# Kernel tuning notes

Measured on AMD Instinct MI355X. Metric: run time of the kernel, lower is better.

Reference implementation:

```python
import math
import jax, jax.numpy as jnp
from jax import lax
import numpy as np

D_MODEL = 2048
BATCH = 4
SEQ = 4096
DEPTH = 2

MIX_WIDTH = D_MODEL
HEAD_DIM = 128
ROPE_DIM = HEAD_DIM // 4
ROPE_THETA = 500000.0
EPS = 1e-6

MOBA_HEADS = 4
MOBA_WIDTH = MOBA_HEADS * HEAD_DIM
MOBA_BLOCK = 256
MOBA_TOPK = 3
MOBA_Q_CHUNK = 32

NSA_HEADS = 4
NSA_WIDTH = NSA_HEADS * HEAD_DIM
NSA_KV_WIDTH = HEAD_DIM
NSA_CMP_LEN = 32
NSA_CMP_STRIDE = 16
NSA_SEL_BLOCK = 64
NSA_SEL_TOPN = 16
NSA_WINDOW = 512
NSA_Q_CHUNK = 64

S5_WIDTH = 1024
S5_GROUP = 16
S5_GROUPS = S5_WIDTH // S5_GROUP
S5_STATE = 64

IN_SPLITS = (MOBA_WIDTH, MOBA_WIDTH, MOBA_WIDTH, MOBA_WIDTH,
             NSA_WIDTH,
             NSA_KV_WIDTH, NSA_KV_WIDTH, NSA_KV_WIDTH, NSA_KV_WIDTH,
             NSA_KV_WIDTH, NSA_KV_WIDTH,
             NSA_HEADS * 3, NSA_WIDTH,
             S5_WIDTH, S5_WIDTH)
IN_WIDTH = 4 * MOBA_WIDTH + 2 * NSA_WIDTH + 6 * NSA_KV_WIDTH + NSA_HEADS * 3 + 2 * S5_WIDTH


def rms_norm(x, w):
    xf = x.astype(jnp.float32)
    y = xf * lax.rsqrt(jnp.mean(xf * xf, axis=-1, keepdims=True) + EPS)
    return (y * w.astype(jnp.float32)).astype(x.dtype)


def rope_tables(pos):
    inv = ROPE_THETA ** (-jnp.arange(0, ROPE_DIM, 2, dtype=jnp.float32) / ROPE_DIM)
    ang = pos.astype(jnp.float32)[:, None] * inv[None, :]
    return jnp.cos(ang), jnp.sin(ang)


def apply_rope(x, cos, sin):
    half = ROPE_DIM // 2
    x1, x2, xp = x[..., :half], x[..., half:ROPE_DIM], x[..., ROPE_DIM:]
    c, s = cos.astype(x.dtype), sin.astype(x.dtype)
    return jnp.concatenate([x1 * c - x2 * s, x2 * c + x1 * s, xp], axis=-1)


def moba_attention(q, k, v):
    b, h, s, dh = q.shape
    nb = -(-s // MOBA_BLOCK)
    pad = nb * MOBA_BLOCK - s
    kp = jnp.pad(k, ((0, 0), (0, 0), (0, pad), (0, 0)))
    vp = jnp.pad(v, ((0, 0), (0, 0), (0, pad), (0, 0)))
    kb = kp.reshape(b, h, nb, MOBA_BLOCK, dh)
    vb = vp.reshape(b, h, nb, MOBA_BLOCK, dh)
    k_mean = jnp.mean(kb.astype(jnp.float32), axis=3)
    topk = min(MOBA_TOPK, nb)
    n_sel = topk * MOBA_BLOCK
    scale = dh ** -0.5
    bi = jnp.arange(b)[:, None, None, None]
    hi = jnp.arange(h)[None, :, None, None]
    blk = jnp.arange(nb)

    def chunk(c):
        start = c * MOBA_Q_CHUNK
        t = start + jnp.arange(MOBA_Q_CHUNK)
        own = start // MOBA_BLOCK
        qc = lax.dynamic_slice_in_dim(q, start, MOBA_Q_CHUNK, axis=2)
        gate = jnp.einsum('bhqd,bhnd->bhqn', qc.astype(jnp.float32), k_mean)
        gate = jnp.where(blk < own, gate, -jnp.inf)
        _, idx = lax.top_k(gate, topk)
        keep = idx < own
        k_sel = kb[bi, hi, idx]
        v_sel = vb[bi, hi, idx]
        s_sel = jnp.einsum('bhqd,bhqnkd->bhqnk', qc, k_sel).astype(jnp.float32) * scale
        s_sel = jnp.where(keep[..., None], s_sel, -jnp.inf).reshape(b, h, MOBA_Q_CHUNK, n_sel)
        k_own = lax.dynamic_slice_in_dim(kp, own * MOBA_BLOCK, MOBA_BLOCK, axis=2)
        v_own = lax.dynamic_slice_in_dim(vp, own * MOBA_BLOCK, MOBA_BLOCK, axis=2)
        s_own = jnp.einsum('bhqd,bhkd->bhqk', qc, k_own).astype(jnp.float32) * scale
        kpos = own * MOBA_BLOCK + jnp.arange(MOBA_BLOCK)
        s_own = jnp.where(kpos[None, :] <= t[:, None], s_own, -jnp.inf)
        p = jax.nn.softmax(jnp.concatenate([s_sel, s_own], axis=-1), axis=-1).astype(v.dtype)
        p_sel = p[..., :n_sel].reshape(b, h, MOBA_Q_CHUNK, topk, MOBA_BLOCK)
        return (jnp.einsum('bhqnk,bhqnkd->bhqd', p_sel, v_sel)
                + jnp.einsum('bhqk,bhkd->bhqd', p[..., n_sel:], v_own))

    out = lax.map(chunk, jnp.arange(s // MOBA_Q_CHUNK))
    return out.transpose(1, 2, 0, 3, 4).reshape(b, h, s, dh)


def nsa_attention(q, kc_tok, vc_tok, ks, vs, kw, vw, gates, kc_norm, pe_k, pe_v,
                  ck_w1, ck_w2, cv_w1, cv_w2):
    b, h, s, dh = q.shape
    scale = dh ** -0.5
    t_all = jnp.arange(s)
    n_cmp = (s - NSA_CMP_LEN) // NSA_CMP_STRIDE + 1
    tok = np.arange(n_cmp)[:, None] * NSA_CMP_STRIDE + np.arange(NSA_CMP_LEN)[None, :]
    end = tok[:, -1]

    def compress(x_tok, pe, w1, w2):
        blocks = (x_tok[:, tok] + pe).reshape(b, n_cmp, NSA_CMP_LEN * dh)
        return jax.nn.gelu(blocks @ w1) @ w2

    k_cmp = compress(kc_tok, pe_k, ck_w1, ck_w2)
    v_cmp = compress(vc_tok, pe_v, cv_w1, cv_w2)
    cos_c, sin_c = rope_tables(jnp.asarray(end, jnp.float32))
    k_cmp = apply_rope(rms_norm(k_cmp, kc_norm), cos_c, sin_c)
    valid = jnp.asarray(end)[None, :] <= t_all[:, None]
    s_cmp = jnp.einsum('bhsd,bnd->bhsn', q, k_cmp).astype(jnp.float32) * scale
    p_cmp = jax.nn.softmax(jnp.where(valid, s_cmp, jnp.float32(-1e30)), axis=-1)
    p_cmp = jnp.where(valid, p_cmp, 0.0)
    o_cmp = jnp.einsum('bhsn,bnd->bhsd', p_cmp.astype(v_cmp.dtype), v_cmp)
    n_sel = s // NSA_SEL_BLOCK
    ci = np.arange(n_cmp)[:, None] * NSA_CMP_STRIDE
    sj = np.arange(n_sel)[None, :] * NSA_SEL_BLOCK
    overlap = ((ci < sj + NSA_SEL_BLOCK) & (ci + NSA_CMP_LEN > sj)).astype(np.float32)
    imp = jnp.einsum('bhsn,nj->bsj', p_cmp, jnp.asarray(overlap))
    n_top = min(NSA_SEL_TOPN, n_sel)
    ks_b = ks.reshape(b, n_sel, NSA_SEL_BLOCK, dh)
    vs_b = vs.reshape(b, n_sel, NSA_SEL_BLOCK, dh)
    kw_pad = jnp.pad(kw, ((0, 0), (NSA_WINDOW, 0), (0, 0)))
    vw_pad = jnp.pad(vw, ((0, 0), (NSA_WINDOW, 0), (0, 0)))
    bi = jnp.arange(b)[:, None, None]
    sel_ids = jnp.arange(n_sel)[None, :]

    def chunk(c):
        start = c * NSA_Q_CHUNK
        t = start + jnp.arange(NSA_Q_CHUNK)
        qc = lax.dynamic_slice_in_dim(q, start, NSA_Q_CHUNK, axis=2)
        cur = (t // NSA_SEL_BLOCK)[:, None]
        score = lax.dynamic_slice_in_dim(imp, start, NSA_Q_CHUNK, axis=1)
        score = jnp.where(sel_ids <= cur, score, -jnp.inf)
        forced = (sel_ids == 0) | (sel_ids == cur) | (sel_ids == cur - 1)
        score = jnp.where(forced, jnp.inf, score)
        _, idx = lax.top_k(score, n_top)
        kpos = idx[..., None] * NSA_SEL_BLOCK + jnp.arange(NSA_SEL_BLOCK)
        smask = kpos <= t[None, :, None, None]
        k_g = ks_b[bi, idx]
        v_g = vs_b[bi, idx]
        s_sel = jnp.einsum('bhqd,bqnkd->bhqnk', qc, k_g).astype(jnp.float32) * scale
        s_sel = jnp.where(smask[:, None], s_sel, -jnp.inf).reshape(b, h, NSA_Q_CHUNK, n_top * NSA_SEL_BLOCK)
        p_sel = jax.nn.softmax(s_sel, axis=-1).astype(vs.dtype).reshape(b, h, NSA_Q_CHUNK, n_top, NSA_SEL_BLOCK)
        o_sel = jnp.einsum('bhqnk,bqnkd->bhqd', p_sel, v_g)
        k_win = lax.dynamic_slice_in_dim(kw_pad, start, NSA_WINDOW + NSA_Q_CHUNK, axis=1)
        v_win = lax.dynamic_slice_in_dim(vw_pad, start, NSA_WINDOW + NSA_Q_CHUNK, axis=1)
        wpos = start - NSA_WINDOW + jnp.arange(NSA_WINDOW + NSA_Q_CHUNK)
        wmask = ((wpos[None, :] <= t[:, None]) & (wpos[None, :] > t[:, None] - NSA_WINDOW)
                 & (wpos[None, :] >= 0))
        s_win = jnp.einsum('bhqd,bkd->bhqk', qc, k_win).astype(jnp.float32) * scale
        p_win = jax.nn.softmax(jnp.where(wmask, s_win, -jnp.inf), axis=-1).astype(vw.dtype)
        o_win = jnp.einsum('bhqk,bkd->bhqd', p_win, v_win)
        return o_sel, o_win

    o_sel, o_win = lax.map(chunk, jnp.arange(s // NSA_Q_CHUNK))
    o_sel = o_sel.transpose(1, 2, 0, 3, 4).reshape(b, h, s, dh)
    o_win = o_win.transpose(1, 2, 0, 3, 4).reshape(b, h, s, dh)
    g = gates.astype(q.dtype)
    return g[..., 0:1] * o_cmp + g[..., 1:2] * o_sel + g[..., 2:3] * o_win


def _complex_affine_combine(e1, e2):
    a1r, a1i, b1r, b1i = e1
    a2r, a2i, b2r, b2i = e2
    return (a2r * a1r - a2i * a1i,
            a2r * a1i + a2i * a1r,
            a2r * b1r - a2i * b1i + b2r,
            a2r * b1i + a2i * b1r + b2i)


def s5_ssm(u, a_re, a_im, b_re, b_im, c_re, c_im, d, log_dt):
    bsz, s, _ = u.shape
    uf = u.astype(jnp.float32)
    ug = uf.reshape(bsz, s, S5_GROUPS, S5_GROUP)
    dt = jnp.exp(log_dt.astype(jnp.float32))[:, None]
    ar, ai = a_re.astype(jnp.float32), a_im.astype(jnp.float32)
    mag = jnp.exp(dt * ar)
    ang = dt * ai
    abar_r, abar_i = mag * jnp.cos(ang), mag * jnp.sin(ang)
    nr, ni = abar_r - 1.0, abar_i
    den = ar * ar + ai * ai
    fr = (nr * ar + ni * ai) / den
    fi = (ni * ar - nr * ai) / den
    br, bim = b_re.astype(jnp.float32), b_im.astype(jnp.float32)
    bbar_r = fr[..., None] * br - fi[..., None] * bim
    bbar_i = fr[..., None] * bim + fi[..., None] * br
    bu_r = jnp.einsum('bsgc,gpc->sbgp', ug, bbar_r)
    bu_i = jnp.einsum('bsgc,gpc->sbgp', ug, bbar_i)
    a_r = jnp.broadcast_to(abar_r, (s, 1, S5_GROUPS, S5_STATE))
    a_i = jnp.broadcast_to(abar_i, (s, 1, S5_GROUPS, S5_STATE))
    _, _, x_r, x_i = lax.associative_scan(_complex_affine_combine, (a_r, a_i, bu_r, bu_i), axis=0)
    y = (jnp.einsum('sbgp,gcp->bsgc', x_r, c_re.astype(jnp.float32))
         - jnp.einsum('sbgp,gcp->bsgc', x_i, c_im.astype(jnp.float32)))
    y = y.reshape(bsz, s, S5_WIDTH) + d.astype(jnp.float32) * uf
    return y.astype(u.dtype)


def hybrid_layer(x, norm_w, w_in, w_out, moba_q_norm, moba_k_norm, nsa_q_norm, nsa_kc_norm,
                 nsa_ks_norm, nsa_kw_norm, nsa_pe_k, nsa_pe_v, nsa_cmp_k_w1, nsa_cmp_k_w2,
                 nsa_cmp_v_w1, nsa_cmp_v_w2, s5_a_re, s5_a_im, s5_b_re, s5_b_im, s5_c_re, s5_c_im,
# ... rest of the reference not shown
```

## Files before the change

### kernel.hip

```cpp
#include <hip/hip_runtime.h>
#include <stdint.h>
#include <cstdio>

typedef unsigned short bf16;
typedef short bf16x8 __attribute__((ext_vector_type(8)));
typedef float f32x4 __attribute__((ext_vector_type(4)));
typedef unsigned u32x4 __attribute__((ext_vector_type(4)));
typedef unsigned u32x2 __attribute__((ext_vector_type(2)));
#define LAS __attribute__((address_space(3)))
__device__ __forceinline__ int otid() { int t = threadIdx.x; asm volatile("" : "+v"(t)); return t; }

constexpr int NB = 4, SEQ = 4096, DM = 2048, NT = NB * SEQ, NL = 2;
constexpr int INW = 5900;
constexpr int NP = 5888;
constexpr int O_MQ = 0, O_MK = 512, O_MV = 1024, O_MZ = 1536, O_NQ = 2048, O_KC = 2560, O_VC = 2688, O_KS = 2816, O_VS = 2944,
              O_KW = 3072, O_VW = 3200, O_NZ = 3328, O_SU = 3840, O_SZ = 4864;
constexpr int SRC_NG = 3328;
constexpr int NCMP = 255;
constexpr float EPSN = 1e-6f;
constexpr float SCALE = 0.08838834764831845f;

constexpr size_t MiB = 1u << 20;
constexpr size_t WS_CTL = 0;
constexpr size_t WS_WIN = 1 * MiB;
// ... 171 lines not shown
#undef PG8_SB
#undef PG8_STAGE
#undef PG8_LDA
#undef PG8_LDB
#undef PG8_MMA
#undef PG8_WAIT_V
#undef PG8_WAIT_L
#undef PG8_BAR
#undef PG8_SCHED
}
}

struct EpiProj {
    static constexpr bool PERM = true;
    bf16* O; bf16* ug; const float* rs; const float *nw0, *nw1, *nw2, *nw3, *nw4; const float2* cs; float* kmean; LAS unsigned char* xl;
    struct Pre { float r0, r1; };
    __device__ __forceinline__ Pre pre(const pg8::Unit& u, int wr) const { const float* p = rs + u.pm * 256 + 64 * wr + (otid() & 63); Pre q; q.r0 = p[0]; q.r1 = p[128]; return q; }
    __device__ __forceinline__ static int nid(int h) { return h < 4 ? 0 : h < 8 ? 1 : (h >= 16 && h < 20) ? 2 : h == 22 ? 3 : h == 24 ? 4 : -1; }
    __device__ __forceinline__ void operator()(const f32x4 (&acc)[2][2][4][2], const pg8::Unit& u, int wr, int wc, int fr, int fq, const Pre& pr) const {
        const float rsv[2] = {pr.r0, pr.r1};
        const int row0 = u.pm * 256 + wr * 64 + fr, col0 = u.pn * 256 + wc * 32 + 8 * fq;
        const int n0 = nid(2 * u.pn), n1 = nid(2 * u.pn + 1);
        if (n0 < 0 && n1 < 0) {
            const bool su = (u.pn >= O_SU / 256) && (u.pn < O_SZ / 256);
            const int cs0 = col0 - O_SU;
#pragma unroll
            for (int ai = 0; ai < 2; ++ai)
#pragma unroll
                for (int m = 0; m < 4; ++m) {
                    const float r = __shfl(rsv[ai], m * 16 + fr);
                    const int row = row0 + ai * 128 + m * 16;
                    bf16* rowp = su ? ug + (((size_t)((row >> 12) * 64 + (cs0 >> 4)) * SEQ + (row & (SEQ - 1))) * 16 + (cs0 & 8)) : O + (size_t)row * NP + col0;
                    const size_t bjs = su ? (size_t)8 * SEQ * 16 : (size_t)128;
#pragma unroll
                    for (int bj = 0; bj < 2; ++bj) { const f32x4 v0 = acc[ai][bj][m][0] * r, v1 = acc[ai][bj][m][1] * r;
                        u32x4 w; w.x = pg8::cvt_pk_bf16(v0[0], v0[1]); w.y = pg8::cvt_pk_bf16(v0[2], v0[3]); w.z = pg8::cvt_pk_bf16(v1[0], v1[1]); w.w = pg8::cvt_pk_bf16(v1[2], v1[3]);
                        *(u32x4*)(rowp + bj * bjs) = w; }
                }
            return;
        }
        LAS float* part = (LAS float*)xl;
        LAS float* ksum = (LAS float*)(xl + 8192);
#pragma unroll
        for (int ai = 0; ai < 2; ++ai)
#pragma unroll
            for (int m = 0; m < 4; ++m) {
                const float r = __shfl(rsv[ai], m * 16 + fr);
#pragma unroll
                for (int bj = 0; bj < 2; ++bj) { const f32x4 v0 = acc[ai][bj][m][0] * r, v1 = acc[ai][bj][m][1] * r;
                    float ss = (v0[0] * v0[0] + v0[1] * v0[1]) + (v0[2] * v0[2] + v0[3] * v0[3]) + (v1[0] * v1[0] + v1[1] * v1[1]) + (v1[2] * v1[2] + v1[3] * v1[3]);
                    ss += __shfl_xor(ss, 16); ss += __shfl_xor(ss, 32);
                    if (fq == 0) part[((ai * 128 + wr * 64 + m * 16 + fr) * 2 + bj) * 4 + wc] = ss; }
            }
        { const int t = otid(); if (t < 32) ((LAS float*)(xl + 10240))[t] = ((const float*)(cs + 16 * 16))[t]; }
        asm volatile("s_waitcnt lgkmcnt(0)" ::: "memory"); __builtin_amdgcn_s_barrier(); asm volatile("" ::: "memory");
        float csum[2][8];
#pragma unroll
        for (int bj = 0; bj < 2; ++bj)
#pragma unroll
            for (int e = 0; e < 8; ++e) csum[bj][e] = 0.f;
        f32x4 wq[2][2];
#pragma unroll
        for (int bj = 0; bj < 2; ++bj) { const int ni = bj ? n1 : n0;
            const float* wp = (ni <= 0 ? nw0 : ni == 1 ? nw1 : ni == 2 ? nw2 : ni == 3 ? nw3 : nw4) + wc * 32 + 8 * fq;
            wq[bj][0] = *(const f32x4*)wp; wq[bj][1] = *(const f32x4*)(wp + 4); }
        f32x4 ccur[4];
        const int ol = otid() & 63, ofr = ol & 15, ofq1 = (ol >> 4) & 1;
        { const f32x4* c4 = (const f32x4*)(cs + (size_t)((u.pm * 256 + wr * 64 + ofr) & (SEQ - 1)) * 16 + 8 * ofq1);
#pragma unroll
          for (int q = 0; q < 4; ++q) ccur[q] = c4[q]; }
        const LAS f32x4* rotl = (const LAS f32x4*)(xl + 10240) + 4 * ofq1;
#pragma unroll
        for (int ai = 0; ai < 2; ++ai)
#pragma unroll
            for (int m = 0; m < 4; ++m) {
                const float r = __shfl(rsv[ai], m * 16 + fr);
                const int rl = ai * 128 + wr * 64 + m * 16 + fr;
                bf16* rowp = O + (size_t)(u.pm * 256 + rl) * NP + col0;
#pragma unroll
                for (int bj = 0; bj < 2; ++bj) {
                    const int ni = bj ? n1 : n0;
                    float v[8];
#pragma unroll
                    for (int e = 0; e < 8; ++e) v[e] = ((e < 4) ? acc[ai][bj][m][0][e & 3] : acc[ai][bj][m][1][e & 3]) * r;
                    if (ni >= 0) {
                        const f32x4 p4 = *(const LAS f32x4*)(part + (rl * 2 + bj) * 4);
                        const float rn = 1.0f / sqrtf(((p4[0] + p4[1]) + (p4[2] + p4[3])) * (1.0f / 128.0f) + EPSN);
#pragma unroll
                        for (int e = 0; e < 8; ++e) v[e] *= rn * ((e < 4) ? wq[bj][0][e & 3] : wq[bj][1][e & 3]);
                        if (wc == 0) {
#pragma unroll
                            for (int e = 0; e < 8; ++e) { const float other = __shfl_xor(v[e], 32); const float cx = ccur[e >> 1][2 * (e & 1)], cy = ccur[e >> 1][2 * (e & 1) + 1];
                                v[e] = (fq < 2) ? (v[e] * cx - other * cy) : (v[e] * cx + other * cy); }
                        }
                        if (ni == 1) {
#pragma unroll
                            for (int e = 0; e < 8; ++e) csum[bj][e] += v[e];
                        }
                    }
                    u32x4 w; w.x = pg8::cvt_pk_bf16(v[0], v[1]); w.y = pg8::cvt_pk_bf16(v[2], v[3]); w.z = pg8::cvt_pk_bf16(v[4], v[5]); w.w = pg8::cvt_pk_bf16(v[6], v[7]);
                    *(u32x4*)(rowp + bj * 128) = w;
                }
                if (wc == 0 && ai * 4 + m < 7) {
                    const int steps = (ai == 0 && m == 3) ? 5 : 1;
#pragma unroll
                    for (int q = 0; q < 4; ++q) { const f32x4 rot = rotl[q];
#pragma unroll
                        for (int st = 0; st < steps; ++st)
#pragma unroll
                            for (int h = 0; h < 2; ++h) { const float c = ccur[q][2 * h], sn = ccur[q][2 * h + 1], rc = rot[2 * h], rsn = rot[2 * h + 1];
                                ccur[q][2 * h] = c * rc - sn * rsn; ccur[q][2 * h + 1] = sn * rc + c * rsn; } }
                }
                asm volatile("" ::: "memory");
            }
        if (n0 == 1) {
#pragma unroll
            for (int bj = 0; bj < 2; ++bj)
#pragma unroll
                for (int e = 0; e < 8; ++e) { float s = csum[bj][e]; s += __shfl_xor(s, 1); s += __shfl_xor(s, 2); s += __shfl_xor(s, 4); s += __shfl_xor(s, 8);
                    if (fr == 0) ksum[wr * 256 + bj * 128 + wc * 32 + 8 * fq + e] = s; }
            asm volatile("s_waitcnt lgkmcnt(0)" ::: "memory"); __builtin_amdgcn_s_barrier(); asm volatile("" ::: "memory");
            const int tid = otid();
            if (tid < 256) { const int h = 2 * u.pn + (tid >> 7) - 4, b = u.pm >> 4, n = u.pm & 15;
                kmean[((size_t)(b * 4 + h) * 16 + n) * 128 + (tid & 127)] = (ksum[tid] + ksum[256 + tid]) * (1.0f / 256.0f); }
        }
    }
};
struct EpiGlu {
    static constexpr bool PERM = true;
    bf16* mixed; const bf16* y5; const bf16* proj;
    struct Pre {};
    __device__ __forceinline__ Pre pre(const pg8::Unit&, int) const { return Pre{}; }
    __device__ __forceinline__ void operator()(const f32x4 (&acc)[2][2][4][2], const pg8::Unit& u, int wr, int wc, int fr, int fq, const Pre&) const {
        const int row0 = u.pm * 256 + wr * 64 + fr, col0 = u.pn * 256 + wc * 32 + 8 * fq;
#pragma unroll
        for (int ai = 0; ai < 2; ++ai) {
            u32x4 yv[4][2], zv[4][2];
#pragma unroll
            for (int m = 0; m < 4; ++m)
#pragma unroll
                for (int bj = 0; bj < 2; ++bj) { const size_t row = (size_t)(row0 + ai * 128 + m * 16); const int col = col0 + bj * 128;
                    yv[m][bj] = *(const u32x4*)(y5 + row * 1024 + col); zv[m][bj] = *(const u32x4*)(proj + row * NP + O_SZ + col); }
            asm volatile("" ::: "memory");
#pragma unroll
            for (int m = 0; m < 4; ++m) {
                const size_t row = (size_t)(row0 + ai * 128 + m * 16);
#pragma unroll
                for (int bj = 0; bj < 2; ++bj) {
                    const int col = col0 + bj * 128;
                    float o[8];
#pragma unroll
                    for (int e = 0; e < 8; ++e) {
                        const float a = (e < 4) ? acc[ai][bj][m][0][e & 3] : acc[ai][bj][m][1][e & 3];
                        const unsigned yw = yv[m][bj][e >> 1], zw = zv[m][bj][e >> 1];
                        const float y = (e & 1) ? __uint_as_float(yw & 0xffff0000u) : __uint_as_float(yw << 16);
                        const float z = (e & 1) ? __uint_as_float(zw & 0xffff0000u) : __uint_as_float(zw << 16);
                        o[e] = y * sigmoidf_(a) * siluf_(z);
                    }
                    u32x4 w; w.x = pg8::cvt_pk_bf16(o[0], o[1]); w.y = pg8::cvt_pk_bf16(o[2], o[3]); w.z = pg8::cvt_pk_bf16(o[4], o[5]); w.w = pg8::cvt_pk_bf16(o[6], o[7]);
                    *(u32x4*)(mixed + row * DM + 1024 + col) = w;
                }
            }
        }
    }
};
struct EpiOut {
    static constexpr bool PERM = true;
    float* out; bf16* xb; float* ssqp; int last; float* rs; unsigned* cnt; LAS unsigned* fl;
    struct Pre {};
    __device__ __forceinline__ Pre pre(const pg8::Unit&, int) const { return Pre{}; }
    __device__ __forceinline__ void operator()(const f32x4 (&acc)[2][2][4][2], const pg8::Unit& u, int wr, int wc, int fr, int fq, const Pre&) const {
        const int row0 = u.pm * 256 + wr * 64 + fr, col0 = u.pn * 256 + wc * 32 + 8 * fq;
        u32x4 xv[2][4][2];
#pragma unroll
        for (int ai = 0; ai < 2; ++ai)
#pragma unroll
            for (int m = 0; m < 4; ++m)
#pragma unroll
                for (int bj = 0; bj < 2; ++bj) xv[ai][m][bj] = *(const u32x4*)(xb + (size_t)(row0 + ai * 128 + m * 16) * DM + col0 + bj * 128);
        asm volatile("" ::: "memory");
#pragma unroll
        for (int ai = 0; ai < 2; ++ai) {
#pragma unroll
            for (int m = 0; m < 4; ++m) {
                const size_t row = (size_t)(row0 + ai * 128 + m * 16);
                float ss = 0.f;
#pragma unroll
                for (int bj = 0; bj < 2; ++bj) {
                    const size_t off = row * DM + col0 + bj * 128;
                    const u32x4 xw = xv[ai][m][bj];
                    f32x4 a, b;
                    a[0] = __uint_as_float(xw.x << 16) + acc[ai][bj][m][0][0]; a[1] = __uint_as_float(xw.x & 0xffff0000u) + acc[ai][bj][m][0][1];
                    a[2] = __uint_as_float(xw.y << 16) + acc[ai][bj][m][0][2]; a[3] = __uint_as_float(xw.y & 0xffff0000u) + acc[ai][bj][m][0][3];
                    b[0] = __uint_as_float(xw.z << 16) + acc[ai][bj][m][1][0]; b[1] = __uint_as_float(xw.z & 0xffff0000u) + acc[ai][bj][m][1][1];
                    b[2] = __uint_as_float(xw.w << 16) + acc[ai][bj][m][1][2]; b[3] = __uint_as_float(xw.w & 0xffff0000u) + acc[ai][bj][m][1][3];
                    if (last) { *(f32x4*)(out + off) = a; *(f32x4*)(out + off + 4) = b; }
                    else {
                        ss += ((a[0] * a[0] + a[1] * a[1]) + (a[2] * a[2] + a[3] * a[3])) + ((b[0] * b[0] + b[1] * b[1]) + (b[2] * b[2] + b[3] * b[3]));
                        u32x4 w; w.x = pg8::cvt_pk_bf16(a[0], a[1]); w.y = pg8::cvt_pk_bf16(a[2], a[3]); w.z = pg8::cvt_pk_bf16(b[0], b[1]); w.w = pg8::cvt_pk_bf16(b[2], b[3]);
                        *(u32x4*)(xb + off) = w;
                    }
                }
                if (!last) {
                    ss += __shfl_xor(ss, 16); ss += __shfl_xor(ss, 32);
                    if (fq == 0) ssqp[row * 32 + u.pn * 4 + wc] = ss;
                }
            }
        }
        if (!last) {
            const int tid = otid();
            asm volatile("s_waitcnt vmcnt(0)" ::: "memory"); __builtin_amdgcn_s_barrier();
            if (tid == 0) { __builtin_amdgcn_fence(__ATOMIC_RELEASE, "agent"); asm volatile("s_waitcnt vmcnt(0)" ::: "memory");
                const unsigned old = __hip_atomic_fetch_add(cnt + u.pm, 1u, __ATOMIC_RELAXED, __HIP_MEMORY_SCOPE_AGENT);
                if (old == 7u) { __builtin_amdgcn_fence(__ATOMIC_ACQUIRE, "agent"); asm volatile("s_waitcnt vmcnt(0)" ::: "memory"); }
                fl[0] = old; }
            asm volatile("s_waitcnt lgkmcnt(0)" ::: "memory"); __builtin_amdgcn_s_barrier(); asm volatile("" ::: "memory");
            if (fl[0] == 7u) { asm volatile("; last arriver" ::: "memory");
                if (tid < 256) { const f32x4* sp = (const f32x4*)(ssqp + (size_t)(u.pm * 256 + tid) * 32); float s = 0.f;
#pragma unroll
                    for (int i = 0; i < 8; ++i) { const f32x4 v = sp[i]; s += (v[0] + v[1]) + (v[2] + v[3]); }
                    rs[u.pm * 256 + tid] = 1.0f / sqrtf(s * (1.0f / DM) + EPSN); }
            }
        }
    }
};

struct Params {
    const float* in[25];
    float* out;
    unsigned char* ws;
    int ph_lo, ph_hi;
};
constexpr int LDS_BYTES = 147456;
constexpr int NWAVES = 8;

namespace a1 { __device__ __forceinline__ void prep_w1(const Params& P, LAS unsigned char* lds); }
namespace s5 { __device__ __forceinline__ void tables_task(const Params& P, LAS unsigned char* lds, const int l, const int g, const int part); }
__device__ __forceinline__ void p0_transpose_item(const float* W, int ldsrc, int srccol0, int K, const float* kscale, bf16* WT, int n0, int k0, LAS float* scr, int lane) {
    float tv[32];
#pragma unroll
    for (int i = 0; i < 32; ++i) tv[i] = W[(size_t)(k0 + 2 * i + (lane >> 5)) * ldsrc + srccol0 + (lane & 31)];
#pragma unroll
    for (int i = 0; i < 32; ++i) { const int kk = 2 * i + (lane >> 5); float v = tv[i]; if (kscale) v *= kscale[k0 + kk]; scr[kk * 33 + (lane & 31)] = v; }
    asm volatile("s_waitcnt lgkmcnt(0)" ::: "memory");
    const int c = lane & 7;
#pragma unroll
    for (int j = 0; j < 4; ++j) { const int n = (lane >> 3) + 8 * j; const LAS float* s = scr + (8 * c) * 33 + n;
        u32x4 o; o.x = pk2(s[0 * 33], s[1 * 33]); o.y = pk2(s[2 * 33], s[3 * 33]); o.z = pk2(s[4 * 33], s[5 * 33]); o.w = pk2(s[6 * 33], s[7 * 33]);
        *(u32x4*)(WT + (size_t)(n0 + n) * K + k0 + 8 * c) = o; }
    asm volatile("s_waitcnt lgkmcnt(0)" ::: "memory");
}
__device__ __forceinline__ void phase_prep(const Params& P, LAS unsigned char* lds) {
    const int tid = otid(), lane = tid & 63, wave = tid >> 6;
    LAS float* scr = (LAS float*)(lds + wave * 16384);
    const int gw = blockIdx.x * NWAVES + wave, NGW = gridDim.x * NWAVES;
    constexpr int I_IN = (DM / 64) * (NP / 32), I_OUT = (DM / 64) * (DM / 32), I_GLU = (1024 / 64) * (1024 / 32);
    constexpr int PER_L = I_IN + I_OUT + I_GLU;
    for (int pass = 0; pass < 2; ++pass) {
    if ((pass == 0) == ((blockIdx.x & 1) == 0)) {
    for (int it = gw; it < NL * PER_L; it += NGW) {
        const int l = it / PER_L; int r = it % PER_L;
        if (r < I_IN) { const int nb = r % (NP / 32), kb = r / (NP / 32), n0 = nb * 32, src = n0 + (n0 >= SRC_NG ? 12 : 0);
            p0_transpose_item(P.in[2] + (size_t)l * DM * INW, INW, src, DM, P.in[1] + l * DM, (bf16*)(P.ws + WS_WIN + l * WIN_BYTES), n0, kb * 64, scr, lane); continue; }
        r -= I_IN;
        if (r < I_OUT) { const int nb = r % (DM / 32), kb = r / (DM / 32);
            p0_transpose_item(P.in[3] + (size_t)l * DM * DM, DM, nb * 32, DM, nullptr, (bf16*)(P.ws + WS_WOUT + l * WOUT_BYTES), nb * 32, kb * 64, scr, lane); continue; }
        r -= I_OUT;
        { const int nb = r % 32, kb = r / 32;
            p0_transpose_item(P.in[24] + (size_t)l * 1024 * 1024, 1024, nb * 32, 1024, nullptr, (bf16*)(P.ws + WS_GLU + l * GLU_BYTES), nb * 32, kb * 64, scr, lane); }
    }
    const float* x = P.in[0]; bf16* xb = (bf16*)(P.ws + WS_XB); float* rs = (float*)(P.ws + WS_RS);
    for (int m = gw; m < NT; m += NGW) {
        const f32x4* xr = (const f32x4*)(x + (size_t)m * DM) + lane;
        u32x2* o8 = (u32x2*)(xb + (size_t)m * DM) + lane;
        float s = 0.f;
#pragma unroll
        for (int j = 0; j < 8; ++j) { const f32x4 v = xr[64 * j]; s += (v[0] * v[0] + v[1] * v[1]) + (v[2] * v[2] + v[3] * v[3]); u32x2 w; w.x = pk2(v[0], v[1]); w.y = pk2(v[2], v[3]); o8[64 * j] = w; }
        s = wave_sum(s);
        if (lane == 0) rs[m] = 1.0f / sqrtf(s * (1.0f / DM) + EPSN);
    }
    float2* cs = (float2*)(P.ws + WS_ROPE);
    for (int i = blockIdx.x * blockDim.x + tid; i < SEQ * 16; i += gridDim.x * blockDim.x) {
        double s, c; dsincos((double)(i >> 4) * INVF[i & 15], s, c); cs[i] = make_float2((float)c, (float)s);
    }
    } else {
        for (int t = blockIdx.x; t < NL * 64 * 4; t += gridDim.x) s5::tables_task(P, lds, t >> 8, (t >> 2) & 63, t & 3);
    }
    __syncthreads();
    }
    a1::prep_w1(P, lds);
    if (blockIdx.x == 0) {
        int* order = (int*)(P.ws + WS_ORDER);
        const int u = tid; const int cu = (u < 256) ? (2 * (u & 63) + 46) : (8 * ((u - 256) & 15) + 9);
        int rank = 0;
        for (int v = 0; v < 512; ++v) { const int cv = (v < 256) ? (2 * (v & 63) + 46) : (8 * ((v - 256) & 15) + 9); rank += (cv > cu || (cv == cu && v < u)) ? 1 : 0; }
        order[rank] = u;
    }
}

__device__ __forceinline__ void phase_gemm1(const Params& P, LAS unsigned char* lds, int l) {
    pg8::Gemm g{(const bf16*)(P.ws + WS_XB), (const bf16*)(P.ws + WS_WIN + l * WIN_BYTES), NT, NP, DM, DM};
    pg8::StaticOrder S; S.init(NT, NP, gridDim.x, blockIdx.x, 1);
    EpiProj E{(bf16*)(P.ws + WS_PROJ), (bf16*)(P.out + SUG_OFF), (const float*)(P.ws + WS_RS), P.in[4] + l * 128, P.in[5] + l * 128, P.in[6] + l * 128, P.in[8] + l * 128, P.in[9] + l * 128,
              (const float2*)(P.ws + WS_ROPE), (float*)(P.ws + WS_KMEAN), lds + 131072};
    pg8::gemm_phase<EpiProj, pg8::StaticOrder>(lds, g, S, E);
}
__device__ __forceinline__ void phase_out(const Params& P, LAS unsigned char* lds, int l) {
    pg8::Gemm g{(const bf16*)(P.ws + WS_MIXED), (const bf16*)(P.ws + WS_WOUT + l * WOUT_BYTES), NT, DM, DM, DM};
    pg8::StaticOrder S; S.init(NT, DM, gridDim.x, blockIdx.x);
    EpiOut E{P.out, (bf16*)(P.ws + WS_XB), (float*)(P.ws + WS_SSQP), l == NL - 1 ? 1 : 0, (float*)(P.ws + WS_RS), (unsigned*)(P.ws + WS_CTL) + 2048 + 64 * l, (LAS unsigned*)(lds + 131072 + 12288)};
    pg8::gemm_phase<EpiOut, pg8::StaticOrder>(lds, g, S, E);
}

namespace att {
typedef short s16x4 __attribute__((ext_vector_type(4)));
typedef float f32x16 __attribute__((ext_vector_type(16)));
constexpr int SHM_K = 16384, SHM_V = 16384;
constexpr int OFF_V = 0, OFF_K = 2 * SHM_V, OFF_WS = 2 * SHM_V + 2 * SHM_K;
constexpr int OFF_X = OFF_WS + 8 * 256;
constexpr unsigned WINF = 0x7fffffffu;
constexpr float THR = 8.f;
#define KSWZ(row, colB) ((row) * 256 + ((colB) ^ (((row) & 7) << 4)))
#define SBAR() __builtin_amdgcn_sched_barrier(0)
__device__ __forceinline__ int v_st(int k, int c) { const int kk = (k & ~0xC) | ((k & 4) << 1) | ((k & 8) >> 1); return ((kk >> 3) * 4 + (c >> 5)) * 512 + ((kk & 7) * 32 + (c & 31)) * 2; }
__device__ __forceinline__ int v_rd_base(int lane) { return ((lane & 3) << 3) | (((lane >> 2) & 3) << 6) | (((lane >> 4) & 1) << 5) | (((lane >> 5) & 1) << 8); }
constexpr int v_rd_off(int d0, int ks, int half) { return d0 * 512 + ks * 4096 + half * 2048; }
__device__ __forceinline__ int crow(int r, int hi) { return (r & 3) + 8 * (r >> 2) + 4 * hi; }
__device__ __forceinline__ unsigned cvtpk(float lo, float hi) { unsigned r; asm volatile("v_cvt_pk_bf16_f32 %0, %1, %2" : "=v"(r) : "v"(lo), "v"(hi)); return r; }

__device__ __forceinline__ void mask_tile(f32x16& p0, f32x16& p1, int dq, unsigned W) {
// ... 589 lines not shown
        for (int k = 0; k < 8; ++k) { a0[k] = *(const bf16x8*)(xb + 16 * k); a1[k] = *(const bf16x8*)(xq + 16 * k); bw[k] = wf[k * 64]; }
        __builtin_amdgcn_sched_barrier(0);
#pragma unroll
        for (int k = 0; k < 8; ++k) { acc0 = __builtin_amdgcn_mfma_f32_32x32x16_bf16(a0[k], bw[k], acc0, 0, 0, 0); acc1 = __builtin_amdgcn_mfma_f32_32x32x16_bf16(a1[k], bw[k], acc1, 0, 0, 0); }
        __builtin_amdgcn_sched_barrier(0);
        xb += 128; wf += 8 * 64;
    }
    LAS float* red = (LAS float*)lds;
    LAS float* rsl = red + 8 * 64 * 12;
    if (r32 < 12) {
#pragma unroll
        for (int r = 0; r < 16; ++r) { const int rw = (r & 3) + 8 * (r >> 2) + 4 * hi;
            red[(wid * 64 + rw) * 12 + r32] = acc0[r]; red[(wid * 64 + 32 + rw) * 12 + r32] = acc1[r]; }
    }
    if (tid < 64) rsl[tid] = ((const float*)(P.ws + WS_RS))[task * 64 + tid];
    __syncthreads();
    for (int i = tid; i < 64 * 12; i += 512) { float s = 0.f;
#pragma unroll
        for (int w = 0; w < 8; ++w) s += red[w * 768 + i];
        ((float*)(P.ws + WS_GATES))[(size_t)task * 768 + i] = sigmoidf_(s * rsl[i / 12]); }
}
__device__ __forceinline__ void cmp_task(const Params& P, LAS unsigned char* lds, const int l, const int which, const int b, const int nb) {
    const int tid = otid(), wid = __builtin_amdgcn_readfirstlane(tid >> 6), lane = tid & 63, r32 = lane & 31, hi = lane >> 5;
    const int n0 = 32 * nb, cb = wid & 3, kh = wid >> 2;
    LAS float* red = (LAS float*)lds;
    LAS bf16* hid = (LAS bf16*)(lds + 4 * 32 * 33 * 4);
    LAS float* ot = (LAS float*)(lds + 4 * 32 * 33 * 4 + 32 * 136 * 2);
    {
        const int n = min(n0 + r32, NCMP - 1);
        const bf16* tokbase = (const bf16*)(P.ws + WS_PROJ) + (size_t)(b * SEQ + 16 * n) * NP + (which ? O_VC : O_KC) + 8 * hi;
        const bf16x8* wf = (const bf16x8*)(P.ws + WS_W1F) + ((size_t)((l * 2 + which) * 4 + cb) * 256 + kh * 128) * 64 + lane;
        const bf16* tok = tokbase + (size_t)(kh * 16) * NP;
        f32x16 acc = f32x16{}, acc2 = f32x16{};
#pragma unroll 1
        for (int t = 0; t < 16; ++t) {
            bf16x8 A[8], Bf[8];
            const bf16x8* wq = wf + 4 * 64;
#pragma unroll
            for (int k = 0; k < 4; ++k) { A[k] = *(const bf16x8*)(tok + k * 16); A[4 + k] = *(const bf16x8*)(tok + (4 + k) * 16); Bf[k] = wf[k * 64]; Bf[4 + k] = wq[k * 64]; }
            __builtin_amdgcn_sched_barrier(0);
#pragma unroll
            for (int k = 0; k < 8; k += 2) { acc = __builtin_amdgcn_mfma_f32_32x32x16_bf16(A[k], Bf[k], acc, 0, 0, 0); acc2 = __builtin_amdgcn_mfma_f32_32x32x16_bf16(A[k + 1], Bf[k + 1], acc2, 0, 0, 0); }
            __builtin_amdgcn_sched_barrier(0);
            tok += NP; wf += 8 * 64;
        }
        acc += acc2;
        if (kh == 1) {
#pragma unroll
            for (int r = 0; r < 16; ++r) red[(cb * 32 + (r & 3) + 8 * (r >> 2) + 4 * hi) * 33 + r32] = acc[r];
        }
        __syncthreads();
        if (kh == 0) { float cst = 0.f;
            { const float* cp = (const float*)(P.ws + WS_CST) + (size_t)((l * 2 + which) * 64) * 128 + cb * 32 + r32;
#pragma unroll 8
              for (int sl = 0; sl < 64; ++sl) cst += cp[sl * 128]; }
#pragma unroll
            for (int r = 0; r < 16; ++r) { const int rw = (r & 3) + 8 * (r >> 2) + 4 * hi;
                hid[rw * 136 + cb * 32 + r32] = (bf16)f2bf(geluf_(acc[r] + red[(cb * 32 + rw) * 33 + r32] + cst)); } }
        __syncthreads();
    }
    if (wid < 4) {
        const bf16x8* w2f = (const bf16x8*)(P.ws + WS_W2F) + ((size_t)((l * 2 + which) * 4 + wid) * 8) * 64 + lane;
        f32x16 acc = f32x16{};
#pragma unroll
        for (int ks = 0; ks < 8; ++ks) acc = __builtin_amdgcn_mfma_f32_32x32x16_bf16(*(const LAS bf16x8*)(hid + r32 * 136 + 16 * ks + 8 * hi), w2f[ks * 64], acc, 0, 0, 0);
#pragma unroll
        for (int r = 0; r < 16; ++r) ot[((r & 3) + 8 * (r >> 2) + 4 * hi) * 132 + wid * 32 + r32] = acc[r];
    }
    __syncthreads();
    {
        const int r = tid >> 4, jg = tid & 15, j2 = jg * 8;
        float o[8];
        { const f32x4 oa = *(const LAS f32x4*)(ot + r * 132 + j2), ob = *(const LAS f32x4*)(ot + r * 132 + j2 + 4);
#pragma unroll
          for (int e = 0; e < 4; ++e) { o[e] = oa[e]; o[4 + e] = ob[e]; } }
        const int n = n0 + r;
        if (which == 0) {
            float ss = 0.f;
#pragma unroll
            for (int e = 0; e < 8; ++e) ss += o[e] * o[e];
            ss += __shfl_xor(ss, 1); ss += __shfl_xor(ss, 2); ss += __shfl_xor(ss, 4); ss += __shfl_xor(ss, 8);
            const float rs = 1.0f / sqrtf(ss * (1.0f / 128.0f) + EPSN);
            const float* kcn = P.in[7] + l * 128 + j2;
            const float2* cs = (const float2*)(P.ws + WS_ROPE) + (size_t)min(16 * n + 31, SEQ - 1) * 16 + (jg & 1) * 8;
#pragma unroll
            for (int e = 0; e < 8; ++e) { o[e] = o[e] * rs * kcn[e];
                const float other = __shfl_xor(o[e], 2);
                if (jg < 4) { const float2 c = cs[e]; o[e] = (jg < 2) ? (o[e] * c.x - other * c.y) : (o[e] * c.x + other * c.y); } }
        }
        u32x4 w; w.x = pk2(o[0], o[1]); w.y = pk2(o[2], o[3]); w.z = pk2(o[4], o[5]); w.w = pk2(o[6], o[7]);
        if (n >= NCMP) w = (u32x4){0u, 0u, 0u, 0u};
        *(u32x4*)((bf16*)(P.ws + WS_CMPB) + ((size_t)(which * NB + b) * 256 + n) * 128 + j2) = w;
    }
}
__device__ __forceinline__ void prep_w1(const Params& P, LAS unsigned char* lds) {
    const int tid = otid();
    const int gt = blockIdx.x * 512 + tid, GT = gridDim.x * 512;
    for (int fl = gt; fl < NL * 2 * 65536; fl += GT) {
        const int lw = fl >> 16, rem = fl & 65535, lane = rem & 63, ks = (rem >> 6) & 255, cb = rem >> 14;
        const float* w1 = P.in[(lw & 1) ? 14 : 12] + (size_t)(lw >> 1) * 4096 * 128;
        const float* src = w1 + (size_t)(16 * ks + 8 * (lane >> 5)) * 128 + 32 * cb + (lane & 31);
        u32x4 o; o.x = pk2(src[0], src[128]); o.y = pk2(src[256], src[384]); o.z = pk2(src[512], src[640]); o.w = pk2(src[768], src[896]);
        *(u32x4*)((bf16*)(P.ws + WS_W1F) + (size_t)fl * 8) = o;
    }
    for (int fl = gt; fl < NL * 2 * 4 * 8 * 64; fl += GT) {
        const int lw = fl >> 11, cb = (fl >> 9) & 3, ks = (fl >> 6) & 7, lane = fl & 63;
        const float* w2 = P.in[(lw & 1) ? 15 : 13] + (size_t)(lw >> 1) * 16384 + (size_t)(16 * ks + 8 * (lane >> 5)) * 128 + 32 * cb + (lane & 31);
        u32x4 o; o.x = pk2(w2[0], w2[128]); o.y = pk2(w2[256], w2[384]); o.z = pk2(w2[512], w2[640]); o.w = pk2(w2[768], w2[896]);
        *(u32x4*)((bf16*)(P.ws + WS_W2F) + (size_t)fl * 8) = o;
    }
    for (int fl = gt; fl < NL * 128 * 64; fl += GT) {
        const int l = fl >> 13, ks = (fl >> 6) & 127, lane = fl & 63, n = lane & 31, k0 = 16 * ks + 8 * (lane >> 5);
        float v[8];
#pragma unroll
        for (int e = 0; e < 8; ++e) v[e] = (n < 12) ? P.in[1][l * DM + k0 + e] * P.in[2][(size_t)l * DM * INW + (size_t)(k0 + e) * INW + SRC_NG + n] : 0.f;
        u32x4 o; o.x = pk2(v[0], v[1]); o.y = pk2(v[2], v[3]); o.z = pk2(v[4], v[5]); o.w = pk2(v[6], v[7]);
        *(u32x4*)((bf16*)(P.ws + WS_WGF) + (size_t)fl * 8) = o;
    }
// ... 25 lines not shown
        while (__hip_atomic_load(cnt, __ATOMIC_RELAXED, __HIP_MEMORY_SCOPE_AGENT) < target) { __builtin_amdgcn_s_sleep(4); if (++sp > (1u << 22)) break; }
        __builtin_amdgcn_fence(__ATOMIC_ACQUIRE, "agent"); asm volatile("s_waitcnt vmcnt(0)" ::: "memory"); }
    __syncthreads();
}
struct OneUnit { int pm, pn; __device__ __forceinline__ bool next(int i, pg8::Unit& u) const { if (i != 0) return false; u.pm = pm; u.pn = pn; return true; } };

__device__ __forceinline__ void phase_mid(const Params& P, LAS unsigned char* lds, int l) {
    unsigned* ctl = (unsigned*)(P.ws + WS_CTL) + 64 * 8 * l;
    const int* order = (const int*)(P.ws + WS_ORDER);
    LAS int* slot = (LAS int*)(lds + LDS_BYTES - 64);
    bool small_ok = false; unsigned s5_ok = 0u;
    for (;;) {
        __syncthreads();
        if (otid() == 0) slot[0] = (int)__hip_atomic_fetch_add(ctl, 1u, __ATOMIC_RELAXED, __HIP_MEMORY_SCOPE_AGENT);
        __syncthreads();
        const int u = slot[0];
        if (u >= 1344) break;
        if (u < 64) { a1::cmp_task(P, lds, l, u >> 5, (u >> 3) & 3, u & 7); unit_done(ctl + 64); }
        else if (u < 320) { a1::gates_task(P, lds, l, u - 64); unit_done(ctl + 64); }
        else if (u < 576) { const int v = u - 320; s5::unit(P, lds, l, v >> 6, v & 63); unit_done(ctl + 128 + 64 * (v >> 6)); }
        else if (u < 1088) { const int id = order[u - 576];
            if (id < 256) { if (!small_ok) { unit_wait(ctl + 64, 320u); small_ok = true; } att::nsa_unit(P, lds, id >> 6, id & 63); }
            else { const int v = id - 256; att::moba_unit(P, lds, v >> 6, (v >> 4) & 3, v & 15); } }
        else { const int t = u - 1088, pm = t >> 2, b = pm >> 4;
            if (!((s5_ok >> b) & 1u)) { unit_wait(ctl + 128 + 64 * b, 64u); s5_ok |= 1u << b; }
            pg8::Gemm g{(const bf16*)(P.ws + WS_Y5), (const bf16*)(P.ws + WS_GLU + l * GLU_BYTES), NT, 1024, 1024, 1024};
            OneUnit S{pm, t & 3};
            EpiGlu E{(bf16*)(P.ws + WS_MIXED), (const bf16*)(P.ws + WS_Y5), (const bf16*)(P.ws + WS_PROJ)};
            pg8::gemm_phase<EpiGlu, OneUnit>(lds, g, S, E); }
    }
}

#define XB_TMO      128
#define XB_XCNT(j)  (256  + 64 * (j))
#define XB_XSUB(j)  (1280 + 64 * (j))
#define XB_XGEN(j)  (2304 + 64 * (j))
#define XB_TOP      3328
#define XB_TOPGEN   3392
#define XCD_BAR_WORDS 3456
#define XB_SPIN_CAP (1u << 18)
__device__ __forceinline__ unsigned xb_ld(unsigned* p)              { return __hip_atomic_load(p, __ATOMIC_RELAXED, __HIP_MEMORY_SCOPE_AGENT); }
__device__ __forceinline__ unsigned xb_add(unsigned* p, unsigned v) { return __hip_atomic_fetch_add(p, v, __ATOMIC_RELAXED, __HIP_MEMORY_SCOPE_AGENT); }
__device__ __forceinline__ unsigned xb_xcc_id() { return (unsigned)__builtin_amdgcn_s_getreg((3 << 11) | 20) & 0xFu; }
#define XB_SPIN(cond, bar) do { unsigned _sp = 0; while (cond) { __builtin_amdgcn_s_sleep(1); \
    if ((++_sp & 255u) == 0u) { if (xb_ld(&(bar)[XB_TMO])) break; if (_sp > XB_SPIN_CAP) { atomicAdd(&(bar)[XB_TMO], 1u); break; } } } } while (0)
struct XcdBarrier { unsigned* bar; unsigned x; volatile LAS unsigned* st; };
__device__ __forceinline__ XcdBarrier xcd_barrier_post(unsigned* bar, volatile LAS unsigned* st) {
    XcdBarrier b; b.bar = bar; b.x = xb_xcc_id(); b.st = st;
    if (threadIdx.x == 0) (void)xb_add(&bar[XB_XCNT(b.x)], 1u);
    return b;
}
__device__ __forceinline__ void xcd_barrier_complete(unsigned* bar, unsigned x, unsigned& nloc, unsigned& nx) {
    const unsigned G = gridDim.x * gridDim.y * gridDim.z;
    unsigned sum, cnt, mine, sp = 0u;
    for (;;) {
        sum = 0u; cnt = 0u; mine = 0u;
#pragma unroll
        for (unsigned j = 0; j < 16; ++j) { const unsigned c = xb_ld(&bar[XB_XCNT(j)]); sum += c; cnt += (c > 0u) ? 1u : 0u; mine = (j == x) ? c : mine; }
        if (sum == G) break;
        __builtin_amdgcn_s_sleep(1);
        if ((++sp & 255u) == 0u) { if (xb_ld(&bar[XB_TMO])) break; if (sp > XB_SPIN_CAP) { atomicAdd(&bar[XB_TMO], 1u); break; } }
    }
    nloc = mine > 0u ? mine : 1u; nx = cnt > 0u ? cnt : 1u;
}
__device__ __forceinline__ void xcd_barrier(const XcdBarrier& b) {
    asm volatile("s_waitcnt vmcnt(0)" ::: "memory");
    __syncthreads();
    if (threadIdx.x == 0) {
        unsigned* bar = b.bar;
        __builtin_amdgcn_s_waitcnt(0);
        unsigned nloc = b.st[0], nx = b.st[1];
        if (nloc == 0u) { xcd_barrier_complete(bar, b.x, nloc, nx); b.st[0] = nloc; b.st[1] = nx; }
        const unsigned old = xb_add(&bar[XB_XSUB(b.x)], 1u);
        const unsigned gen = old / nloc;
        if (old + 1u == (gen + 1u) * nloc) {
            __builtin_amdgcn_fence(__ATOMIC_RELEASE, "agent");
            asm volatile("s_waitcnt vmcnt(0)" ::: "memory");
            const unsigned og = xb_add(&bar[XB_TOP], 1u);
            const unsigned tg = og / nx;
            if (og + 1u == (tg + 1u) * nx) xb_add(&bar[XB_TOPGEN], 1u);
            else XB_SPIN(xb_ld(&bar[XB_TOPGEN]) == tg, bar);
            __builtin_amdgcn_fence(__ATOMIC_ACQUIRE, "agent");
            xb_add(&bar[XB_XGEN(b.x)], 1u);
            asm volatile("s_waitcnt vmcnt(0)" ::: "memory");
        } else {
            XB_SPIN(xb_ld(&bar[XB_XGEN(b.x)]) == gen, bar);
            __builtin_amdgcn_fence(__ATOMIC_ACQUIRE, "agent");
            asm volatile("s_waitcnt vmcnt(0)" ::: "memory");
        }
    }
    __syncthreads();
}

__global__ void __launch_bounds__(512, 2) k_mega(Params P) {
    extern __shared__ __attribute__((aligned(16))) unsigned char lds_raw[];
    LAS unsigned char* lds = (LAS unsigned char*)lds_raw;
    const int lo = P.ph_lo, hi = P.ph_hi;
#define IN(k) (lo <= (k) && (k) < hi)
    volatile LAS unsigned* bst = (volatile LAS unsigned*)(lds + LDS_BYTES - 32);
    if (threadIdx.x < 2) bst[threadIdx.x] = 0u;
    __syncthreads();
    const XcdBarrier bar = xcd_barrier_post((unsigned*)(P.ws + WS_CTL) + 4096, bst);
#define SEAM(k) do { if (IN(k) && IN((k) + 1)) xcd_barrier(bar); } while (0)
    if (IN(0)) phase_prep(P, lds);
    SEAM(0);
    for (int l = 0; l < NL; ++l) {
        if (IN(1 + 3 * l)) phase_gemm1(P, lds, l);
        SEAM(1 + 3 * l);
        if (IN(2 + 3 * l)) phase_mid(P, lds, l);
        SEAM(2 + 3 * l);
        if (IN(3 + 3 * l)) phase_out(P, lds, l);
        SEAM(3 + 3 * l);
    }
#undef SEAM
#undef IN
}

extern "C" void kernel_launch(void* const* d_in, const int* in_sizes, int n_in, void* d_out, int out_size, void* d_ws, size_t ws_size, hipStream_t stream) {
    static int grid = 0;
    if (grid == 0) {
        if (ws_size < WS_END) { fprintf(stderr, "kernel_launch: workspace too small (%zu < %zu)\n", ws_size, (size_t)WS_END); grid = -1; return; }
        int dev = 0, cus = 0;
        hipGetDevice(&dev); hipDeviceGetAttribute(&cus, hipDeviceAttributeMultiprocessorCount, dev);
        hipFuncSetAttribute((const void*)k_mega, hipFuncAttributeMaxDynamicSharedMemorySize, LDS_BYTES);
        int per_cu = 0;
// ... 16 lines not shown
```

Measured before the change: 1.905 ms.

## Load RoPE tables per row, batch loads before compute, parallelize barrier count scan

The QKV epilogue no longer advances cos/sin by repeated complex rotation from an LDS table. It now reads the exact cos/sin row from the table for every row tile and prefetches the next row one step ahead. Several loops (residual load in the out epilogue, the rmsnorm prologue, the compression-state sum, the W2 MFMA weight loads) are split so all loads issue before a sched_barrier, giving more memory-level parallelism. In the cross-XCD barrier setup, 16 lanes read the per-XCD counters in parallel with a shuffle reduction instead of one thread reading them serially. The trade-off is more global loads of the RoPE table, more live registers, and changed scheduling in the out epilogue, which now processes one ai half at a time.

Measured after the change: 1.864 ms. 1.02x faster.

```diff
diff --git a/kernel.hip b/kernel.hip
--- a/kernel.hip
+++ b/kernel.hip
@@ -247,7 +247,6 @@
                     ss += __shfl_xor(ss, 16); ss += __shfl_xor(ss, 32);
                     if (fq == 0) part[((ai * 128 + wr * 64 + m * 16 + fr) * 2 + bj) * 4 + wc] = ss; }
             }
-        { const int t = otid(); if (t < 32) ((LAS float*)(xl + 10240))[t] = ((const float*)(cs + 16 * 16))[t]; }
         asm volatile("s_waitcnt lgkmcnt(0)" ::: "memory"); __builtin_amdgcn_s_barrier(); asm volatile("" ::: "memory");
         float csum[2][8];
 #pragma unroll
@@ -259,12 +258,11 @@
         for (int bj = 0; bj < 2; ++bj) { const int ni = bj ? n1 : n0;
             const float* wp = (ni <= 0 ? nw0 : ni == 1 ? nw1 : ni == 2 ? nw2 : ni == 3 ? nw3 : nw4) + wc * 32 + 8 * fq;
             wq[bj][0] = *(const f32x4*)wp; wq[bj][1] = *(const f32x4*)(wp + 4); }
-        f32x4 ccur[4];
+        f32x4 cnx[4];
         const int ol = otid() & 63, ofr = ol & 15, ofq1 = (ol >> 4) & 1;
         { const f32x4* c4 = (const f32x4*)(cs + (size_t)((u.pm * 256 + wr * 64 + ofr) & (SEQ - 1)) * 16 + 8 * ofq1);
 #pragma unroll
-          for (int q = 0; q < 4; ++q) ccur[q] = c4[q]; }
-        const LAS f32x4* rotl = (const LAS f32x4*)(xl + 10240) + 4 * ofq1;
+          for (int q = 0; q < 4; ++q) cnx[q] = c4[q]; }
 #pragma unroll
         for (int ai = 0; ai < 2; ++ai)
 #pragma unroll
@@ -272,6 +270,13 @@
                 const float r = __shfl(rsv[ai], m * 16 + fr);
                 const int rl = ai * 128 + wr * 64 + m * 16 + fr;
                 bf16* rowp = O + (size_t)(u.pm * 256 + rl) * NP + col0;
+                f32x4 ccur[4];
+#pragma unroll
+                for (int q = 0; q < 4; ++q) ccur[q] = cnx[q];
+                if (ai * 4 + m < 7) { const int rn_ = (ai * 4 + m + 1 >= 4 ? 128 : 0) + wr * 64 + ((ai * 4 + m + 1) & 3) * 16 + ofr;
+                    const f32x4* c4 = (const f32x4*)(cs + (size_t)((u.pm * 256 + rn_) & (SEQ - 1)) * 16 + 8 * ofq1);
+#pragma unroll
+                    for (int q = 0; q < 4; ++q) cnx[q] = c4[q]; }
 #pragma unroll
                 for (int bj = 0; bj < 2; ++bj) {
                     const int ni = bj ? n1 : n0;
@@ -295,16 +300,6 @@
                     }
                     u32x4 w; w.x = pg8::cvt_pk_bf16(v[0], v[1]); w.y = pg8::cvt_pk_bf16(v[2], v[3]); w.z = pg8::cvt_pk_bf16(v[4], v[5]); w.w = pg8::cvt_pk_bf16(v[6], v[7]);
                     *(u32x4*)(rowp + bj * 128) = w;
-                }
-                if (wc == 0 && ai * 4 + m < 7) {
-                    const int steps = (ai == 0 && m == 3) ? 5 : 1;
-#pragma unroll
-                    for (int q = 0; q < 4; ++q) { const f32x4 rot = rotl[q];
-#pragma unroll
-                        for (int st = 0; st < steps; ++st)
-#pragma unroll
-                            for (int h = 0; h < 2; ++h) { const float c = ccur[q][2 * h], sn = ccur[q][2 * h + 1], rc = rot[2 * h], rsn = rot[2 * h + 1];
-                                ccur[q][2 * h] = c * rc - sn * rsn; ccur[q][2 * h + 1] = sn * rc + c * rsn; } }
                 }
                 asm volatile("" ::: "memory");
             }
@@ -366,16 +361,14 @@
     __device__ __forceinline__ Pre pre(const pg8::Unit&, int) const { return Pre{}; }
     __device__ __forceinline__ void operator()(const f32x4 (&acc)[2][2][4][2], const pg8::Unit& u, int wr, int wc, int fr, int fq, const Pre&) const {
         const int row0 = u.pm * 256 + wr * 64 + fr, col0 = u.pn * 256 + wc * 32 + 8 * fq;
-        u32x4 xv[2][4][2];
-#pragma unroll
-        for (int ai = 0; ai < 2; ++ai)
+#pragma unroll
+        for (int ai = 0; ai < 2; ++ai) {
+            u32x4 xv[4][2];
 #pragma unroll
             for (int m = 0; m < 4; ++m)
 #pragma unroll
-                for (int bj = 0; bj < 2; ++bj) xv[ai][m][bj] = *(const u32x4*)(xb + (size_t)(row0 + ai * 128 + m * 16) * DM + col0 + bj * 128);
-        asm volatile("" ::: "memory");
-#pragma unroll
-        for (int ai = 0; ai < 2; ++ai) {
+                for (int bj = 0; bj < 2; ++bj) xv[m][bj] = *(const u32x4*)(xb + (size_t)(row0 + ai * 128 + m * 16) * DM + col0 + bj * 128);
+            asm volatile("" ::: "memory");
 #pragma unroll
             for (int m = 0; m < 4; ++m) {
                 const size_t row = (size_t)(row0 + ai * 128 + m * 16);
@@ -383,7 +376,7 @@
 #pragma unroll
                 for (int bj = 0; bj < 2; ++bj) {
                     const size_t off = row * DM + col0 + bj * 128;
-                    const u32x4 xw = xv[ai][m][bj];
+                    const u32x4 xw = xv[m][bj];
                     f32x4 a, b;
                     a[0] = __uint_as_float(xw.x << 16) + acc[ai][bj][m][0][0]; a[1] = __uint_as_float(xw.x & 0xffff0000u) + acc[ai][bj][m][0][1];
                     a[2] = __uint_as_float(xw.y << 16) + acc[ai][bj][m][0][2]; a[3] = __uint_as_float(xw.y & 0xffff0000u) + acc[ai][bj][m][0][3];
@@ -469,8 +462,13 @@
         const f32x4* xr = (const f32x4*)(x + (size_t)m * DM) + lane;
         u32x2* o8 = (u32x2*)(xb + (size_t)m * DM) + lane;
         float s = 0.f;
-#pragma unroll
-        for (int j = 0; j < 8; ++j) { const f32x4 v = xr[64 * j]; s += (v[0] * v[0] + v[1] * v[1]) + (v[2] * v[2] + v[3] * v[3]); u32x2 w; w.x = pk2(v[0], v[1]); w.y = pk2(v[2], v[3]); o8[64 * j] = w; }
+        f32x4 xv[8];
+#pragma unroll
+        for (int j = 0; j < 8; ++j) xv[j] = xr[64 * j];
+        __builtin_amdgcn_sched_barrier(0);
+#pragma unroll
+        for (int j = 0; j < 8; ++j) { const f32x4 v = xv[j]; s += (v[0] * v[0] + v[1] * v[1]) + (v[2] * v[2] + v[3] * v[3]); u32x2 w; w.x = pk2(v[0], v[1]); w.y = pk2(v[2], v[3]); o8[64 * j] = w; }
+        __builtin_amdgcn_sched_barrier(0);
         s = wave_sum(s);
         if (lane == 0) rs[m] = 1.0f / sqrtf(s * (1.0f / DM) + EPSN);
     }
@@ -1166,8 +1164,16 @@
         __syncthreads();
         if (kh == 0) { float cst = 0.f;
             { const float* cp = (const float*)(P.ws + WS_CST) + (size_t)((l * 2 + which) * 64) * 128 + cb * 32 + r32;
-#pragma unroll 8
-              for (int sl = 0; sl < 64; ++sl) cst += cp[sl * 128]; }
+#pragma unroll 1
+              for (int s0 = 0; s0 < 64; s0 += 16) {
+                  float cv[16];
+#pragma unroll
+                  for (int i = 0; i < 16; ++i) cv[i] = cp[i * 128];
+                  __builtin_amdgcn_sched_barrier(0);
+#pragma unroll
+                  for (int i = 0; i < 16; ++i) cst += cv[i];
+                  __builtin_amdgcn_sched_barrier(0);
+                  cp += 16 * 128; } }
 #pragma unroll
             for (int r = 0; r < 16; ++r) { const int rw = (r & 3) + 8 * (r >> 2) + 4 * hi;
                 hid[rw * 136 + cb * 32 + r32] = (bf16)f2bf(geluf_(acc[r] + red[(cb * 32 + rw) * 33 + r32] + cst)); } }
@@ -1176,8 +1182,12 @@
     if (wid < 4) {
         const bf16x8* w2f = (const bf16x8*)(P.ws + WS_W2F) + ((size_t)((l * 2 + which) * 4 + wid) * 8) * 64 + lane;
         f32x16 acc = f32x16{};
-#pragma unroll
-        for (int ks = 0; ks < 8; ++ks) acc = __builtin_amdgcn_mfma_f32_32x32x16_bf16(*(const LAS bf16x8*)(hid + r32 * 136 + 16 * ks + 8 * hi), w2f[ks * 64], acc, 0, 0, 0);
+        bf16x8 wb[8];
+#pragma unroll
+        for (int ks = 0; ks < 8; ++ks) wb[ks] = w2f[ks * 64];
+        __builtin_amdgcn_sched_barrier(0);
+#pragma unroll
+        for (int ks = 0; ks < 8; ++ks) acc = __builtin_amdgcn_mfma_f32_32x32x16_bf16(*(const LAS bf16x8*)(hid + r32 * 136 + 16 * ks + 8 * hi), wb[ks], acc, 0, 0, 0);
 #pragma unroll
         for (int r = 0; r < 16; ++r) ot[((r & 3) + 8 * (r >> 2) + 4 * hi) * 132 + wid * 32 + r32] = acc[r];
     }
@@ -1309,25 +1319,34 @@
 }
 __device__ __forceinline__ void xcd_barrier_complete(unsigned* bar, unsigned x, unsigned& nloc, unsigned& nx) {
     const unsigned G = gridDim.x * gridDim.y * gridDim.z;
+    const unsigned lane = (unsigned)otid() & 63u;
     unsigned sum, cnt, mine, sp = 0u;
     for (;;) {
-        sum = 0u; cnt = 0u; mine = 0u;
-#pragma unroll
-        for (unsigned j = 0; j < 16; ++j) { const unsigned c = xb_ld(&bar[XB_XCNT(j)]); sum += c; cnt += (c > 0u) ? 1u : 0u; mine = (j == x) ? c : mine; }
+        const unsigned c = (lane < 16u) ? xb_ld(&bar[XB_XCNT(lane)]) : 0u;
+        sum = c;
+#pragma unroll
+        for (int o = 1; o < 16; o <<= 1) sum += __shfl_xor(sum, o);
+        sum = __shfl(sum, 0);
+        cnt = (unsigned)__popcll(__ballot(c > 0u));
+        mine = __shfl(c, (int)x);
         if (sum == G) break;
         __builtin_amdgcn_s_sleep(1);
-        if ((++sp & 255u) == 0u) { if (xb_ld(&bar[XB_TMO])) break; if (sp > XB_SPIN_CAP) { atomicAdd(&bar[XB_TMO], 1u); break; } }
+        if ((++sp & 255u) == 0u) { if (xb_ld(&bar[XB_TMO])) break; if (sp > XB_SPIN_CAP) { if (lane == 0u) atomicAdd(&bar[XB_TMO], 1u); break; } }
     }
     nloc = mine > 0u ? mine : 1u; nx = cnt > 0u ? cnt : 1u;
 }
 __device__ __forceinline__ void xcd_barrier(const XcdBarrier& b) {
     asm volatile("s_waitcnt vmcnt(0)" ::: "memory");
     __syncthreads();
+    if (threadIdx.x < 64 && b.st[0] == 0u) {
+        unsigned nloc0, nx0; xcd_barrier_complete(b.bar, b.x, nloc0, nx0);
+        if (threadIdx.x == 0) { b.st[0] = nloc0; b.st[1] = nx0; }
+        asm volatile("s_waitcnt lgkmcnt(0)" ::: "memory");
+    }
     if (threadIdx.x == 0) {
         unsigned* bar = b.bar;
         __builtin_amdgcn_s_waitcnt(0);
         unsigned nloc = b.st[0], nx = b.st[1];
-        if (nloc == 0u) { xcd_barrier_complete(bar, b.x, nloc, nx); b.st[0] = nloc; b.st[1] = nx; }
         const unsigned old = xb_add(&bar[XB_XSUB(b.x)], 1u);
         const unsigned gen = old / nloc;
         if (old + 1u == (gen + 1u) * nloc) {
```
